# Optimization experiments

Measured on AMD Instinct MI355X. Metric: run time of the kernel, lower is better.

Reference implementation:

```python
"""Hybrid diffusion / flow-matching backbone: DEPTH layers over latent tokens with an un-noised context prefix.

Inputs:  x (BATCH, SEQ, D_MODEL) latent tokens on a row-major grid of width GRID_W,
         c (BATCH, D_MODEL) conditioning vector, ctx (BATCH, CTX_LEN, D_MODEL) context tokens,
         c_ctx (D_MODEL,) learned conditioning vector for context tokens, plus per-layer weights.
Output:  (BATCH, SEQ, D_MODEL) latent stream after DEPTH layers.

Each layer (same weights for context and latent tokens, adaLN modulation from SiLU(c) or SiLU(c_ctx)):
  1. macaron half-step SwiGLU FFN (residual weight 1/2, adaLN gate)
  2. parallel token mixers on one normalised input through ONE combined input projection:
       A: grouped-query attention, QK-RMSNorm, 2-D axial rotary (latent only), 128-query block sweep
       B: differential attention (two softmax maps, learned lambda, per-head RMSNorm, (1-lambda_init))
       C: Fourier mixing: real part of 2-D DFT over (positions, group channels) per channel group
     each branch -> D_MODEL, merged by per-channel sigmoid gates (one per branch), one output projection
  3. macaron half-step SwiGLU FFN
Latent queries attend in one softmax to all latent keys plus all context keys; context queries attend
only to context keys; the Fourier mixer treats context and latent as separate sequences.
"""
import math
import jax, jax.numpy as jnp
from jax import lax

D_MODEL = 1024
BATCH = 2
SEQ = 8192
DEPTH = 2

GRID_W = 64
CTX_LEN = 256
HEAD_DIM = 64
A_HEADS = 8
A_KV_HEADS = 2
A_GROUP = A_HEADS // A_KV_HEADS
B_HEADS = 4
B_V_DIM = 2 * HEAD_DIM
C_GROUPS = 4
C_GROUP_DIM = 128
N_BRANCH = 3
BRANCH_W = 512
A_Q_W = A_HEADS * HEAD_DIM
A_KV_W = A_KV_HEADS * HEAD_DIM
B_QK_W = B_HEADS * 2 * HEAD_DIM
B_V_W = B_HEADS * B_V_DIM
C_W = C_GROUPS * C_GROUP_DIM
GATE_W = N_BRANCH * D_MODEL
IN_W = A_Q_W + 2 * A_KV_W + 2 * B_QK_W + B_V_W + C_W + GATE_W
D_FF = ((8 * D_MODEL // 3 + 127) // 128) * 128
N_MOD = 9
Q_BLOCK = 128
ROPE_THETA = 10000.0
EPS = 1e-6


def rmsnorm(x, g):
    xf = x.astype(jnp.float32)
    y = xf * lax.rsqrt(jnp.mean(xf * xf, axis=-1, keepdims=True) + EPS)
    return (y * g.astype(jnp.float32)).astype(x.dtype)


def modulate(x, shift, scale):
    return x * (1 + scale[:, None, :]) + shift[:, None, :]


def swiglu(x, wi, wo):
    g, u = jnp.split(x @ wi, 2, axis=-1)
    return (jax.nn.silu(g) * u) @ wo


def ffn_half(h, m, k, g_norm, wi, wo):
    hn = modulate(rmsnorm(h, g_norm), m[3 * k], m[3 * k + 1])
    return h + 0.5 * m[3 * k + 2][:, None, :] * swiglu(hn, wi, wo)


def axial_rope(n_tok):
    rows = n_tok // GRID_W
    row = jnp.repeat(jnp.arange(rows, dtype=jnp.float32), GRID_W)
    col = jnp.tile(jnp.arange(GRID_W, dtype=jnp.float32), rows)
    n_freq = HEAD_DIM // 4
    inv = jnp.power(ROPE_THETA, -jnp.arange(n_freq, dtype=jnp.float32) / n_freq)
    ang = jnp.concatenate([row[:, None] * inv, col[:, None] * inv], axis=-1)
    return jnp.cos(ang), jnp.sin(ang)


def apply_rope(x, cos, sin):
    shp = (1, x.shape[1]) + (1,) * (x.ndim - 3) + (x.shape[-1] // 2,)
    cs = cos.reshape(shp).astype(x.dtype)
    sn = sin.reshape(shp).astype(x.dtype)
    x1, x2 = jnp.split(x, 2, axis=-1)
    return jnp.concatenate([x1 * cs - x2 * sn, x1 * sn + x2 * cs], axis=-1)


def split_projection(z):
    sizes = (A_Q_W, A_KV_W, A_KV_W, B_QK_W, B_QK_W, B_V_W, C_W)
    idx = []
    o = 0
    for s in sizes:
        o += s
        idx.append(o)
    return jnp.split(z, idx, axis=-1)


def project_tokens(hn, w_in, qk_g, cos, sin):
    bn, n = hn.shape[:2]
    qa, ka, va, qb, kb, vb, uc, gl = split_projection(hn @ w_in)
    qa = rmsnorm(qa.reshape(bn, n, A_KV_HEADS, A_GROUP, HEAD_DIM), qk_g[0])
    ka = rmsnorm(ka.reshape(bn, n, A_KV_HEADS, HEAD_DIM), qk_g[1])
    va = va.reshape(bn, n, A_KV_HEADS, HEAD_DIM)
    qb = rmsnorm(qb.reshape(bn, n, B_HEADS, 2, HEAD_DIM), qk_g[2])
    kb = rmsnorm(kb.reshape(bn, n, B_HEADS, 2, HEAD_DIM), qk_g[3])
    vb = vb.reshape(bn, n, B_HEADS, B_V_DIM)
    if cos is not None:
        qa = apply_rope(qa, cos, sin)
        ka = apply_rope(ka, cos, sin)
        qb = apply_rope(qb, cos, sin)
        kb = apply_rope(kb, cos, sin)
    uc = uc.reshape(bn, n, C_GROUPS, C_GROUP_DIM)
    return qa, ka, va, qb, kb, vb, uc, gl


def gqa_attend(q, k, v):
    s = jnp.einsum('bqhgd,bkhd->bhgqk', q.astype(jnp.float32) * HEAD_DIM ** -0.5, k.astype(jnp.float32))
    p = jax.nn.softmax(s, axis=-1)
    return jnp.einsum('bhgqk,bkhd->bqhgd', p.astype(v.dtype), v)


def diff_attend(q, k, v, lam):
    s = jnp.einsum('bqhmd,bkhmd->bhmqk', q.astype(jnp.float32) * HEAD_DIM ** -0.5, k.astype(jnp.float32))
    p = jax.nn.softmax(s, axis=-1)
    p = p[:, :, 0] - lam * p[:, :, 1]
    return jnp.einsum('bhqk,bkhe->bqhe', p.astype(v.dtype), v)


def sweep_query_blocks(fn, q):
    bn, s = q.shape[:2]
    nb = s // Q_BLOCK
    blocks = jnp.moveaxis(q.reshape((bn, nb, Q_BLOCK) + q.shape[2:]), 1, 0)
    out = jnp.moveaxis(lax.map(fn, blocks), 0, 1)
    return out.reshape((bn, s) + out.shape[3:])


def diff_lambda(lp, lam_init):
    lpf = lp.astype(jnp.float32)
    return jnp.exp(jnp.sum(lpf[0] * lpf[1])) - jnp.exp(jnp.sum(lpf[2] * lpf[3])) + lam_init


def fourier_mix(u):
    f = jnp.fft.fft2(u.astype(jnp.float32), axes=(1, 3), norm='ortho')
    return jnp.real(f).astype(u.dtype)


def merge_branches(ya, yb, yc, gl, w_branch, w_out):
    bn, n = ya.shape[:2]
    br = jnp.stack([ya.reshape(bn, n, BRANCH_W), yb.reshape(bn, n, BRANCH_W), yc.reshape(bn, n, BRANCH_W)], axis=2)
    proj = jnp.einsum('bnie,ied->bnid', br, w_branch)
    gates = jax.nn.sigmoid(gl.reshape(bn, n, N_BRANCH, D_MODEL))
    return jnp.sum(gates * proj, axis=2) @ w_out


def setup_inputs(seed: int = 0) -> dict:
    key = jax.random.key(seed)
    ks = jax.random.split(key, 16)
    f32 = jnp.float32
    d = D_MODEL
    x = jax.random.normal(ks[0], (BATCH, SEQ, d), f32)
    c = jax.random.normal(ks[1], (BATCH, d), f32)
    ctx = jax.random.normal(ks[2], (BATCH, CTX_LEN, d), f32)
    c_ctx = jax.random.normal(ks[3], (d,), f32)
    w_ada = jax.random.normal(ks[4], (DEPTH, d, N_MOD * d), f32) * (0.5 * d ** -0.5)
    b_ada = jax.random.normal(ks[5], (DEPTH, N_MOD * d), f32) * 0.02
    norm_g = 1.0 + 0.05 * jax.random.normal(ks[6], (DEPTH, 3, d), f32)
    ffn_wi = jax.random.normal(ks[7], (DEPTH, 2, d, 2 * D_FF), f32) * d ** -0.5
    ffn_wo = jax.random.normal(ks[8], (DEPTH, 2, D_FF, d), f32) * D_FF ** -0.5
    w_in = jax.random.normal(ks[9], (DEPTH, d, IN_W), f32) * d ** -0.5
    qk_g = 1.0 + 0.05 * jax.random.normal(ks[10], (DEPTH, 4, HEAD_DIM), f32)
    diff_lam = 0.1 * jax.random.normal(ks[11], (DEPTH, 4, HEAD_DIM), f32)
    diff_subln_g = 1.0 + 0.05 * jax.random.normal(ks[12], (DEPTH, B_V_DIM), f32)
    w_branch = jax.random.normal(ks[13], (DEPTH, N_BRANCH, BRANCH_W, d), f32) * BRANCH_W ** -0.5
    w_out = jax.random.normal(ks[14], (DEPTH, d, d), f32) * d ** -0.5
    return {"x": x, "c": c, "ctx": ctx, "c_ctx": c_ctx, "w_ada": w_ada, "b_ada": b_ada,
            "norm_g": norm_g, "ffn_wi": ffn_wi, "ffn_wo": ffn_wo, "w_in": w_in, "qk_g": qk_g,
            "diff_lam": diff_lam, "diff_subln_g": diff_subln_g, "w_branch": w_branch, "w_out": w_out}


def reference(x, c, ctx, c_ctx, w_ada, b_ada, norm_g, ffn_wi, ffn_wo, w_in, qk_g,
              diff_lam, diff_subln_g, w_branch, w_out):
    cos, sin = axial_rope(x.shape[1])
    h, hc = x, ctx
    for l in range(DEPTH):
        last = l == DEPTH - 1
        ml = jnp.split(jax.nn.silu(c) @ w_ada[l] + b_ada[l], N_MOD, axis=-1)
        mc = jnp.split(jax.nn.silu(c_ctx)[None] @ w_ada[l] + b_ada[l], N_MOD, axis=-1)

        h = ffn_half(h, ml, 0, norm_g[l, 0], ffn_wi[l, 0], ffn_wo[l, 0])
        hc = ffn_half(hc, mc, 0, norm_g[l, 0], ffn_wi[l, 0], ffn_wo[l, 0])

        hn = modulate(rmsnorm(h, norm_g[l, 1]), ml[3], ml[4])
        hcn = modulate(rmsnorm(hc, norm_g[l, 1]), mc[3], mc[4])
        qa, ka, va, qb, kb, vb, uc, gl = project_tokens(hn, w_in[l], qk_g[l], cos, sin)
        qa_c, ka_c, va_c, qb_c, kb_c, vb_c, uc_c, gl_c = project_tokens(hcn, w_in[l], qk_g[l], None, None)
        lam_init = 0.8 - 0.6 * math.exp(-0.3 * l)
        lam = diff_lambda(diff_lam[l], lam_init)

        ka_all = jnp.concatenate([ka_c, ka], axis=1)
        va_all = jnp.concatenate([va_c, va], axis=1)
        kb_all = jnp.concatenate([kb_c, kb], axis=1)
        vb_all = jnp.concatenate([vb_c, vb], axis=1)
        ya = sweep_query_blocks(lambda qblk: gqa_attend(qblk, ka_all, va_all), qa)
        yb = sweep_query_blocks(lambda qblk: diff_attend(qblk, kb_all, vb_all, lam), qb)
        yb = rmsnorm(yb, diff_subln_g[l]) * (1.0 - lam_init)
        yc = fourier_mix(uc)
        h = h + ml[5][:, None, :] * merge_branches(ya, yb, yc, gl, w_branch[l], w_out[l])

        if not last:
            ya_c = gqa_attend(qa_c, ka_c, va_c)
            yb_c = rmsnorm(diff_attend(qb_c, kb_c, vb_c, lam), diff_subln_g[l]) * (1.0 - lam_init)
            yc_c = fourier_mix(uc_c)
            hc = hc + mc[5][:, None, :] * merge_branches(ya_c, yb_c, yc_c, gl_c, w_branch[l], w_out[l])

        h = ffn_half(h, ml, 2, norm_g[l, 2], ffn_wi[l, 1], ffn_wo[l, 1])
        if not last:
            hc = ffn_half(hc, mc, 2, norm_g[l, 2], ffn_wi[l, 1], ffn_wo[l, 1])
    return h
```

## Files before the change

kernel.hip:

```cpp
#include <hip/hip_runtime.h>
#include <hip/hip_cooperative_groups.h>
#include <hip/hip_bf16.h>
#include <cstdio>
#include <cstdint>
#include <cmath>
namespace cg = cooperative_groups;

#define LAS __attribute__((address_space(3)))
constexpr int LDS_BYTES = 147456, MISC_OFF = 131072 + 320, WTAB_OFF = MISC_OFF + 128;
__device__ __forceinline__ int lane_id() { int l; asm volatile("v_mbcnt_lo_u32_b32 %0, -1, 0\n\tv_mbcnt_hi_u32_b32 %0, -1, %0" : "=&v"(l)); return l; }
__device__ __forceinline__ unsigned hw_slot() { return (unsigned)__builtin_amdgcn_s_getreg((5 << 11) | 4) & 63u; }
__device__ __forceinline__ int my_tid() {
    extern __shared__ __attribute__((aligned(16))) unsigned char lds_raw[];
    const int w = ((volatile LAS int*)((LAS unsigned char*)lds_raw + WTAB_OFF))[hw_slot()];
    return __builtin_amdgcn_readfirstlane(w) * 64 + lane_id();
}

namespace pg8 {
#define PG8_LAS __attribute__((address_space(3)))
typedef unsigned short bf16_t;
typedef short bf16x8 __attribute__((ext_vector_type(8)));
typedef float f32x4 __attribute__((ext_vector_type(4)));
typedef unsigned u32x4 __attribute__((ext_vector_type(4)));
constexpr int BM = 256, BK = 64, HALF = 128, HTB = HALF * BK * 2  , STAGE_BYTES = 8 * HTB, NXCD = 8, WGM = 8;
// ... 345 lines not shown
    for(int i=0;i<4;++i){const int row=i*8+(lane>>3),ch=lane&7; const u32x4 v=*(const u32x4*)(stg+row*64+ch*8); ATTN_STORE16(Ow+(long)row*ldo+ch*8,v);} }
  asm volatile("s_waitcnt lgkmcnt(0)\n\ts_barrier":::"memory");
  #undef DMA_K
  #undef DMA_V
  #undef CMASK
  #undef START
  #undef RESC
  #undef ROT
}
constexpr int ATTN_LDS_BYTES=LDS_BYTES;
#undef SBAR
#undef WAIT_BAR
}


constexpr int NWAVES = 8;
constexpr int DMODEL = 1024, NBATCH = 2, SEQL = 8192, CTXL = 256, RPB = SEQL + CTXL, MROWS = NBATCH * RPB, NLAYER = 2;
constexpr int DFF = 2816, NUP = 2 * DFF, INW = 5888, ZW = 5376, NMODV = 9, MODW = NMODV * DMODEL;
constexpr int ZQA = 0, ZKA = 512, ZVA = 640, ZQB = 768, ZKB = 1280, ZVB = 1792, ZGATE = 2304;
constexpr int TPB = RPB / 256;
constexpr float EPSN = 1e-6f;
constexpr int HN = 4096;

constexpr size_t MiB = 1u << 20, KiB = 1024;
constexpr size_t WS_CTL = 0, CTL_ZERO_BYTES = 64 * KiB;
constexpr size_t WS_MOD = 1 * MiB;
constexpr size_t WS_CAS256 = 1 * MiB + 512 * KiB;
constexpr size_t WS_HC = 2 * MiB;
constexpr size_t WS_WUP0 = 4 * MiB, WS_WDN0 = 15 * MiB, WS_WUP1 = 20 * MiB + 512 * KiB, WS_WDN1 = 31 * MiB + 512 * KiB;
constexpr size_t WS_WIN = 37 * MiB, WS_WC = 47 * MiB + 512 * KiB, WS_WBR = 48 * MiB + 512 * KiB, WS_WOUT = 51 * MiB + 512 * KiB;
constexpr size_t WS_HN = 54 * MiB;
constexpr size_t WS_Z = 87 * MiB;
constexpr size_t WS_T1T = 261 * MiB;
constexpr size_t WS_T2 = 278 * MiB;
constexpr size_t WS_PQ = 295 * MiB;
constexpr size_t WS_CAS = 311 * MiB;
constexpr size_t WS_ROPE = 343 * MiB;
constexpr size_t WS_END = 345 * MiB;
static_assert(WS_Z + (size_t)MROWS * ZW * 2 <= WS_T1T && WS_HN + (size_t)MROWS * DMODEL * 2 <= WS_Z && WS_WOUT + 2 * MiB <= WS_HN, "ws map");
constexpr int CW_BAR = 4096;
constexpr int CW_Q = 1024;


#define GAS __attribute__((address_space(1)))
typedef unsigned short bf16;
typedef unsigned v4u __attribute__((ext_vector_type(4)));
typedef float f32x4 __attribute__((ext_vector_type(4)));
#define LDS_WAIT() asm volatile("s_waitcnt lgkmcnt(0)" ::: "memory")

__device__ __forceinline__ float bf2f(unsigned v) { return __uint_as_float(v << 16); }
__device__ __forceinline__ float bflo(unsigned w) { return __uint_as_float(w << 16); }
__device__ __forceinline__ float bfhi(unsigned w) { return __uint_as_float(w & 0xffff0000u); }
__device__ __forceinline__ unsigned pk2(float lo, float hi) { return pg8::cvt_pk_bf16(lo, hi); }
__device__ __forceinline__ float fexp(float x) { return __builtin_amdgcn_exp2f(x * 1.4426950408889634f); }
__device__ __forceinline__ float sigm(float x) { return __builtin_amdgcn_rcpf(1.0f + fexp(-x)); }
__device__ __forceinline__ float siluf(float x) { return x * sigm(x); }
__device__ __forceinline__ float shfl_xor(float v, int o) { return __builtin_bit_cast(float, __builtin_amdgcn_ds_bpermute((lane_id() ^ o) << 2, __builtin_bit_cast(int, v))); }
__device__ __forceinline__ float wave_sum(float v) {
#pragma unroll
    for (int o = 1; o < 64; o <<= 1) v += shfl_xor(v, o);
    return v;
}

namespace pg8 {
struct EpiStore {
    static constexpr bool PERM = true, AFTER_DRAIN = false;
// ... 25 lines not shown
            for (int m = 0; m < 4; ++m) { const int row = row0 + ai * HALF + m * 16; bf16_t* rowp = H + (size_t)row * ldc + col0;
                const f32x4 g0 = acc[ai][0][m][0], g1 = acc[ai][0][m][1], u0 = acc[ai][1][m][0], u1 = acc[ai][1][m][1];
                u32x4 w; w.x = cvt_pk_bf16(siluf(g0[0]) * u0[0], siluf(g0[1]) * u0[1]); w.y = cvt_pk_bf16(siluf(g0[2]) * u0[2], siluf(g0[3]) * u0[3]);
                w.z = cvt_pk_bf16(siluf(g1[0]) * u1[0], siluf(g1[1]) * u1[1]); w.w = cvt_pk_bf16(siluf(g1[2]) * u1[2], siluf(g1[3]) * u1[3]);
                *(u32x4*)rowp = w; }
    }
};
template <bool ATOMIC> struct EpiResidT {
    static constexpr bool PERM = false, AFTER_DRAIN = false;
    const float* base_lat; const float* base_ctx; float* out_lat; float* out_ctx; const float* gate; float scale;
    __device__ __forceinline__ void operator()(const f32x4 (&acc)[2][2][4][2], const Unit& u, int wr, int wc, int fr_, int fq_) const {
        (void)fr_; (void)fq_; const int ln_ = lane_id(); const int fr = ln_ & 15, fq = ln_ >> 4;
        const int b = u.pm / 33, w = u.pm % 33; const int set = (w == 0) ? 2 : b;
        const size_t toff = (w == 0) ? (size_t)b * 256 * 1024 : ((size_t)b * 8192 + (size_t)(w - 1) * 256) * 1024;
        const float* base = ((w == 0) ? base_ctx : base_lat) + toff; float* out = ((w == 0) ? out_ctx : out_lat) + toff;
        const int frr = fr;
        const int col0 = u.pn * BM + wc * 32 + 4 * fq; const float* gp = gate + set * 9216 + col0;
#pragma unroll
        for (int bj = 0; bj < 2; ++bj)
#pragma unroll
            for (int n = 0; n < 2; ++n) { const f32x4 gv = *(const f32x4*)(gp + bj * HALF + n * 16) * scale;
#pragma unroll
                for (int ai = 0; ai < 2; ++ai) {
#pragma unroll
                    for (int m = 0; m < 4; ++m) { const unsigned off = (unsigned)(ai * HALF + wr * 64 + m * 16 + frr) * 1024u + (unsigned)(col0 + bj * HALF + n * 16);
                        if constexpr (ATOMIC) { float one = 1.0f; asm volatile("" : "+v"(one) :: "memory"); const f32x4 v = (gv * one) * acc[ai][bj][m][n]; __attribute__((address_space(1))) float* ap = (__attribute__((address_space(1))) float*)(out + off); (void)__builtin_amdgcn_global_atomic_fadd_f32(ap, v[0]); (void)__builtin_amdgcn_global_atomic_fadd_f32(ap + 1, v[1]); (void)__builtin_amdgcn_global_atomic_fadd_f32(ap + 2, v[2]); (void)__builtin_amdgcn_global_atomic_fadd_f32(ap + 3, v[3]); asm volatile("" ::: "memory"); }
                        else { const f32x4 bs = *(const f32x4*)(base + off); *(f32x4*)(out + off) = bs + gv * acc[ai][bj][m][n]; } }
                    asm volatile("" ::: "memory"); } }
    }
};
typedef EpiResidT<false> EpiResid;
struct EpiResidA {
    static constexpr bool PERM = false, AFTER_DRAIN = false;
    float* out_ctx; const float* gate; float scale;
    __device__ __forceinline__ void operator()(const f32x4 (&acc)[2][2][4][2], const Unit& u, int wr, int wc, int fr_, int fq_) const {
        (void)fr_; (void)fq_; const int ln_ = lane_id(); const int fr = ln_ & 15, fq = ln_ >> 4;
        const int frr = fr;
        const int col0 = u.pn * BM + wc * 32 + 4 * fq;
        __attribute__((address_space(1))) float* out = (__attribute__((address_space(1))) float*)(out_ctx + (size_t)(u.pm ? 1 : 0) * 256 * 1024) + (unsigned)((wr * 64 + frr) * 1024 + col0);
#pragma unroll
        for (int bj = 0; bj < 2; ++bj)
#pragma unroll
            for (int n = 0; n < 2; ++n) { const f32x4 gv = *(const f32x4*)(gate + col0 + bj * HALF + n * 16) * scale;
#pragma unroll
                for (int ai = 0; ai < 2; ++ai)
#pragma unroll
                    for (int m = 0; m < 4; ++m) { const f32x4 v = gv * acc[ai][bj][m][n]; __attribute__((address_space(1))) float* ap = out + (ai * HALF + m * 16) * 1024 + bj * HALF + n * 16;
                        (void)__builtin_amdgcn_global_atomic_fadd_f32(ap, v[0]); (void)__builtin_amdgcn_global_atomic_fadd_f32(ap + 1, v[1]); (void)__builtin_amdgcn_global_atomic_fadd_f32(ap + 2, v[2]); (void)__builtin_amdgcn_global_atomic_fadd_f32(ap + 3, v[3]); } }
    }
};
struct EpiMerge {
    static constexpr bool PERM = true, AFTER_DRAIN = false;
    const bf16_t* Z; bf16_t* Mo;
    __device__ __forceinline__ void operator()(const f32x4 (&acc)[2][2][4][2], const Unit& u, int wr, int wc, int fr_, int fq_) const {
        (void)fr_; (void)fq_; const int ln_ = lane_id(); const int fr = ln_ & 15, fq = ln_ >> 4;
        const int br = u.pn >> 2, ct = u.pn & 3;
        const int row0 = u.pm * BM + wr * 64 + fr, col0 = ct * BM + wc * 32 + 8 * fq;
#pragma unroll
        for (int ai = 0; ai < 2; ++ai)
#pragma unroll
            for (int m = 0; m < 4; ++m) { const int row = row0 + ai * HALF + m * 16; const bf16_t* gp = Z + (size_t)row * 5376 + 2304 + br * 1024 + col0; bf16_t* mp = Mo + (size_t)row * 1024 + col0;
#pragma unroll
                for (int bj = 0; bj < 2; ++bj) { const u32x4 gw = *(const u32x4*)(gp + bj * HALF); const f32x4 a0 = acc[ai][bj][m][0], a1 = acc[ai][bj][m][1];
                    float r0 = __uint_as_float(gw.x << 16) * a0[0], r1 = __uint_as_float(gw.x & 0xffff0000u) * a0[1], r2 = __uint_as_float(gw.y << 16) * a0[2], r3 = __uint_as_float(gw.y & 0xffff0000u) * a0[3];
                    float r4 = __uint_as_float(gw.z << 16) * a1[0], r5 = __uint_as_float(gw.z & 0xffff0000u) * a1[1], r6 = __uint_as_float(gw.w << 16) * a1[2], r7 = __uint_as_float(gw.w & 0xffff0000u) * a1[3];
                    if (br > 0) { const u32x4 ow = *(const u32x4*)(mp + bj * HALF);
                        r0 += __uint_as_float(ow.x << 16); r1 += __uint_as_float(ow.x & 0xffff0000u); r2 += __uint_as_float(ow.y << 16); r3 += __uint_as_float(ow.y & 0xffff0000u);
                        r4 += __uint_as_float(ow.z << 16); r5 += __uint_as_float(ow.z & 0xffff0000u); r6 += __uint_as_float(ow.w << 16); r7 += __uint_as_float(ow.w & 0xffff0000u); }
                    u32x4 w; w.x = cvt_pk_bf16(r0, r1); w.y = cvt_pk_bf16(r2, r3); w.z = cvt_pk_bf16(r4, r5); w.w = cvt_pk_bf16(r6, r7);
                    *(u32x4*)(mp + bj * HALF) = w; } }
    }
};
struct MergeOrder {
    int G, c, lat;
    __device__ bool next(int i, Unit& u) const { const int grp = (i / 3) * G + c; if (grp >= (lat ? 256 : 264)) return false; int pm = grp >> 2; if (lat) pm = pm + 1 + (pm >= 32); u.pm = pm; u.pn = (grp & 3) + 4 * (i % 3); return true; }
    __device__ __forceinline__ void a_ready(const Unit&) const {}
    __device__ __forceinline__ void done(const Unit&) const {}
    __device__ __forceinline__ size_t aoff(const Unit& u) const { const int br = u.pn >> 2; return (size_t)(br == 0 ? 0 : (br == 1 ? 768 : 1280)) * 2; }
    __device__ __forceinline__ size_t boff(const Unit&) const { return 0; }
};
struct LatOrder {
// ... 160 lines not shown
#pragma unroll
        for (int e = 0; e < 8; ++e) { const int idx = (k * (n0 + e)) & (HN - 1); float sn, co; sincospif((float)idx * (2.0f / HN), &sn, &co); v[e] = sn + co; }
        v4u o; o.x = pk2(v[0], v[1]); o.y = pk2(v[2], v[3]); o.z = pk2(v[4], v[5]); o.w = pk2(v[6], v[7]);
        *(v4u*)(WSP(bf16, WS_CAS) + (size_t)k * HN + n0) = o; }
    for (int it = t0; it < 256 * 256 / 8; it += NT_) { const int k = it >> 5, n0 = (it & 31) * 8; float v[8];
#pragma unroll
        for (int e = 0; e < 8; ++e) { const int idx = (k * (n0 + e)) & 255; float sn, co; sincospif((float)idx * (1.0f / 128.0f), &sn, &co); v[e] = sn + co; }
        v4u o; o.x = pk2(v[0], v[1]); o.y = pk2(v[2], v[3]); o.z = pk2(v[4], v[5]); o.w = pk2(v[6], v[7]);
        *(v4u*)(WSP(bf16, WS_CAS256) + (size_t)k * 256 + n0) = o; }
}
__device__ __forceinline__ void make_mod(Frame& F) {
    LAS float* red = (LAS float*)F.lds;
    for (int item = F.bid; item < 288; item += F.G) {
        const int l = item / 144, cb = item % 144;
        const int c4 = F.lane & 15, ks = F.lane >> 4, slice = F.wave * 4 + ks;
        const float* W = F.w_ada + (size_t)l * 1024 * MODW + cb * 64 + c4 * 4;
        f32x4 a0 = {0.f, 0.f, 0.f, 0.f}, a1 = a0, a2 = a0;
        for (int r = 0; r < 32; ++r) { const int k = slice * 32 + r; const f32x4 w = *(const f32x4*)(W + (size_t)k * MODW);
            const float s0 = siluf(F.c[k]), s1 = siluf(F.c[1024 + k]), s2 = siluf(F.cctx[k]); a0 += w * s0; a1 += w * s1; a2 += w * s2; }
#pragma unroll
        for (int q = 0; q < 4; ++q) { red[(slice * 3 + 0) * 64 + c4 * 4 + q] = a0[q]; red[(slice * 3 + 1) * 64 + c4 * 4 + q] = a1[q]; red[(slice * 3 + 2) * 64 + c4 * 4 + q] = a2[q]; }
        __syncthreads();
        if (F.tid < 192) { const int set = F.tid >> 6, col = F.tid & 63; float s = 0.f;
            for (int sl = 0; sl < 32; ++sl) s += red[(sl * 3 + set) * 64 + col];
            WSP(float, WS_MOD)[((size_t)l * 3 + set) * MODW + cb * 64 + col] = s + F.b_ada[(size_t)l * MODW + cb * 64 + col]; }
        __syncthreads();
    }
}
__device__ __forceinline__ const float* hrow_ptr(const float* lat, const float* ctxp, int row, int& set) {
    const int b = row / RPB, w = row % RPB;
    if (w < CTXL) { set = 2; return ctxp + ((size_t)b * CTXL + w) * 1024; }
    set = b; return lat + ((size_t)b * SEQL + (w - CTXL)) * 1024;
}
__device__ __forceinline__ void norm_mod(Frame& F, const float* lat, const float* ctxp, const float* g, const float* modl  , int ishift, float* copy_ctx = nullptr) {
    const int gw = F.bid * NWAVES + F.wave, NGW = F.G * NWAVES;
    for (int row = gw; row < MROWS; row += NGW) {
        int set; const float* hr = hrow_ptr(lat, ctxp, row, set);
        const float* sh = modl + (size_t)set * MODW + ishift * 1024; const float* sc = sh + 1024;
        f32x4 v[4]; float ss = 0.f;
#pragma unroll
        for (int j = 0; j < 4; ++j) { v[j] = *((const f32x4*)hr + F.lane + 64 * j); ss += (v[j][0] * v[j][0] + v[j][1] * v[j][1]) + (v[j][2] * v[j][2] + v[j][3] * v[j][3]); }
        const float rstd = 1.0f / sqrtf(wave_sum(ss) * (1.0f / 1024.0f) + EPSN);
        if (copy_ctx != nullptr && set == 2) { f32x4* cp = (f32x4*)(copy_ctx + (hr - ctxp)) + F.lane;
#pragma unroll
            for (int j = 0; j < 4; ++j) cp[64 * j] = v[j]; }
        unsigned long long* o8 = (unsigned long long*)(WSP(bf16, WS_HN) + (size_t)row * 1024) + F.lane;
#pragma unroll
        for (int j = 0; j < 4; ++j) { const f32x4 gg = *((const f32x4*)g + F.lane + 64 * j), s1 = *((const f32x4*)sc + F.lane + 64 * j), s0 = *((const f32x4*)sh + F.lane + 64 * j);
            const f32x4 y = v[j] * rstd * gg * (s1 + 1.0f) + s0;
            o8[64 * j] = (unsigned long long)pk2(y[0], y[1]) | ((unsigned long long)pk2(y[2], y[3]) << 32); }
    }
}
__device__ __forceinline__ void make_rope(Frame& F) {
    const int t0 = F.bid * 512 + F.tid, NT_ = F.G * 512;
    float* ct = WSP(float, WS_ROPE); float* st = ct + SEQL * 32;
    for (int it = t0; it < SEQL * 32; it += NT_) { const int s = it >> 5, i = it & 31;
        const float inv = exp2f(-(float)(i & 15) * (13.287712379549449f / 16.0f));
        const float pos = (float)((i < 16) ? (s >> 6) : (s & 63)); float sn, cs; sincosf(pos * inv, &sn, &cs); ct[it] = cs; st[it] = sn; }
}
__device__ __forceinline__ void qk_rope(Frame& F, int l) {
    const int gw = F.bid * NWAVES + F.wave, NGW = F.G * NWAVES;
    const float* qg = F.qk_g + (size_t)l * 256;
    const float* ct = WSP(float, WS_ROPE); const float* st = ct + SEQL * 32;
    for (int row = gw; row < MROWS; row += NGW) {
        const int w = row % RPB; bf16* zr = WSP(bf16, WS_Z) + (size_t)row * ZW;
#pragma unroll
        for (int pass = 0; pass < 2; ++pass) {
            const int q = pass * 64 + F.lane; const bool act = q < 104; const int hv = act ? (q >> 2) : 0, c = q & 3;
            int col, gsel; bool isq;
            if (hv < 8) { col = ZQA + hv * 64; gsel = 0; isq = true; } else if (hv < 10) { col = ZKA + (hv - 8) * 64; gsel = 1; isq = false; }
            else if (hv < 18) { col = ZQB + (hv - 10) * 64; gsel = 2; isq = true; } else { col = ZKB + (hv - 18) * 64; gsel = 3; isq = false; }
            const v4u lo = *(const v4u*)(zr + col + 8 * c), hi = *(const v4u*)(zr + col + 32 + 8 * c);
            float x1[8], x2[8];
            x1[0] = bflo(lo.x); x1[1] = bfhi(lo.x); x1[2] = bflo(lo.y); x1[3] = bfhi(lo.y); x1[4] = bflo(lo.z); x1[5] = bfhi(lo.z); x1[6] = bflo(lo.w); x1[7] = bfhi(lo.w);
// ... 44 lines not shown
    const bf16* OB = WSP(bf16, WS_HN); const bf16* T2 = WSP(bf16, WS_T2); bf16* Z = WSP(bf16, WS_Z);
    for (int row = gw; row < MROWS; row += NGW) {
        const int b = row / RPB, w = row % RPB;
        {
            const v4u a = *(const v4u*)(OB + (size_t)row * 1024 + F.lane * 8), c2 = *(const v4u*)(OB + (size_t)row * 1024 + 512 + F.lane * 8);
            float d[8];
            d[0] = bflo(a.x) - lam * bflo(c2.x); d[1] = bfhi(a.x) - lam * bfhi(c2.x); d[2] = bflo(a.y) - lam * bflo(c2.y); d[3] = bfhi(a.y) - lam * bfhi(c2.y);
            d[4] = bflo(a.z) - lam * bflo(c2.z); d[5] = bfhi(a.z) - lam * bfhi(c2.z); d[6] = bflo(a.w) - lam * bflo(c2.w); d[7] = bfhi(a.w) - lam * bfhi(c2.w);
            float ss = 0.f;
#pragma unroll
            for (int e = 0; e < 8; ++e) ss += d[e] * d[e];
#pragma unroll
            for (int o = 1; o < 16; o <<= 1) ss += shfl_xor(ss, o);
            const float rstd = 1.0f / sqrtf(ss * (1.0f / 128.0f) + EPSN);
            v4u o; o.x = pk2(d[0] * rstd * gsc[0], d[1] * rstd * gsc[1]); o.y = pk2(d[2] * rstd * gsc[2], d[3] * rstd * gsc[3]);
            o.z = pk2(d[4] * rstd * gsc[4], d[5] * rstd * gsc[5]); o.w = pk2(d[6] * rstd * gsc[6], d[7] * rstd * gsc[7]);
            *(v4u*)(Z + (size_t)row * ZW + ZQB + F.lane * 8) = o;
        }
        {
            int mrow; float sc;
            if (w < CTXL) { mrow = b * RPB + ((CTXL - w) & (CTXL - 1)); sc = 0.5f * 0.005524271728019903f; }
            else { const int s = w - CTXL; mrow = b * RPB + CTXL + ((SEQL - s) & (SEQL - 1)); sc = 1.0f / 2048.0f; }
            const int g = F.lane >> 4, j0 = (F.lane & 15) * 8;
            const bf16* rk = T2 + (size_t)row * 512 + g * 128; const v4u mv = *(const v4u*)(T2 + (size_t)mrow * 512 + g * 128 + j0);
            float r[8];
#pragma unroll
            for (int e = 0; e < 8; ++e) r[e] = bf2f(rk[(128 - (j0 + e)) & 127]);
            v4u o; o.x = pk2((r[0] + bflo(mv.x)) * sc, (r[1] + bfhi(mv.x)) * sc); o.y = pk2((r[2] + bflo(mv.y)) * sc, (r[3] + bfhi(mv.y)) * sc);
            o.z = pk2((r[4] + bflo(mv.z)) * sc, (r[5] + bfhi(mv.z)) * sc); o.w = pk2((r[6] + bflo(mv.w)) * sc, (r[7] + bfhi(mv.w)) * sc);
            *(v4u*)(Z + (size_t)row * ZW + ZKB + F.lane * 8) = o;
        }
    }
}
__device__ __forceinline__ void mixer_phase(Frame& F, int l) {
    constexpr int NHL = 128, NHC = 4, NAL = NBATCH * 24 * 32, NAC = NBATCH * 24;
    const int TOTAL = (l == NLAYER - 1) ? NHL + NAL : NHL + NAL + NHC + NAC;
    unsigned* qctr = F.ctl + CW_Q + 64 * l;
    bf16* Z = WSP(bf16, WS_Z);
    for (;;) {
        if (F.tid == 0) F.MISC[0] = __hip_atomic_fetch_add(qctr, 1u, __ATOMIC_RELAXED, __HIP_MEMORY_SCOPE_AGENT);
        __syncthreads();
        const int it = (int)F.MISC[0];
        __syncthreads();
        if (it >= TOTAL) break;
        if (it < NHL) {
            const int b = it >> 6, r = it & 63, par = r >> 5, r2 = r & 31;
            pg8::Gemm g{WSP(bf16, WS_CAS), WSP(bf16, WS_PQ) + (size_t)(b * 2 + par) * 512 * HN, HN, 512, HN, HN, HN};
            pg8::OneUnit S{r2 >> 1, r2 & 1};
            pg8::EpiStore E{WSP(bf16, WS_T2), 512, 1 << 30, b * RPB + CTXL + par, 2};
            pg8::gemm_phase<pg8::EpiStore, pg8::OneUnit, true, true, HN, HN, HN>(F.lds, g, S, E);
        } else if (it >= NHL + NAL && it < NHL + NAL + NHC) {
            const int r = it - NHL - NAL, b = r >> 1;
            pg8::Gemm g{WSP(bf16, WS_CAS256), WSP(bf16, WS_T1T) + (size_t)b * RPB, 256, 512, 256, 256, MROWS};
            pg8::OneUnit S{0, r & 1};
            pg8::EpiStore E{WSP(bf16, WS_T2), 512, 1 << 30, b * RPB, 1};
            pg8::gemm_phase<pg8::EpiStore, pg8::OneUnit, true, true, 256, 256, MROWS>(F.lds, g, S, E);
        } else {
            int r = it - NHL, b, hu, qrow, nt;
            if (r < NAL) { const int qb = r & 31; r >>= 5; hu = r % 24; b = r / 24; qrow = b * RPB + CTXL + qb * 256; nt = RPB / 64; }
            else { r -= NAL + NHC; hu = r % 24; b = r / 24; qrow = b * RPB; nt = CTXL / 64; }
            const bf16 *Qp, *Kp, *Vp; bf16* Op; int po;
            if (hu < 8) { Qp = Z + ZQA + hu * 64; Kp = Z + ZKA + (hu >> 2) * 64; Vp = Z + ZVA + (hu >> 2) * 64; Op = Z + ZQA + hu * 64; po = ZW; }
            else { const int j = hu - 8, h = j >> 2, mm = (j >> 1) & 1, vh = j & 1; Qp = Z + ZQB + (h * 2 + mm) * 64; Kp = Z + ZKB + (h * 2 + mm) * 64; Vp = Z + ZVB + h * 128 + vh * 64;
                   Op = WSP(bf16, WS_HN) + mm * 512 + h * 128 + vh * 64; po = 1024; }
            const size_t kv0 = (size_t)b * RPB;
            attn_body::attn_unit<8>((const attn_body::bf16*)(Qp + (size_t)qrow * ZW), ZW, (const attn_body::bf16*)(Kp + kv0 * ZW), ZW, (const attn_body::bf16*)(Vp + kv0 * ZW), ZW,
                                    (attn_body::bf16*)(Op + (size_t)qrow * po), po, nt, (char*)F.lds);
        }
    }
}

#ifndef MK_PER_PHASE
#define MK_PER_PHASE 0
#endif
constexpr int NPHASE = 1 + 13 * NLAYER;
struct Args { const float* in[15]; float* out; unsigned char* ws; int ph_lo, ph_hi; };
__device__ __forceinline__ void load_frame(Frame& F) {
    const __attribute__((address_space(4))) Args* a = (const __attribute__((address_space(4))) Args*)__builtin_amdgcn_kernarg_segment_ptr();
    asm volatile("" : "+s"(a));
    extern __shared__ __attribute__((aligned(16))) unsigned char lds_raw[];
    F.lds = (LAS unsigned char*)lds_raw; F.MISC = (volatile LAS unsigned*)(F.lds + MISC_OFF);
    int t = my_tid(); asm volatile("" : "+v"(t));
    F.tid = t; F.lane = t & 63; F.wave = __builtin_amdgcn_readfirstlane(t >> 6); F.G = gridDim.x; F.bid = blockIdx.x;
    F.x = a->in[0]; F.c = a->in[1]; F.ctx = a->in[2]; F.cctx = a->in[3]; F.w_ada = a->in[4]; F.b_ada = a->in[5]; F.norm_g = a->in[6]; F.ffn_wi = a->in[7];
    F.ffn_wo = a->in[8]; F.w_in = a->in[9]; F.qk_g = a->in[10]; F.diff_lam = a->in[11]; F.subln_g = a->in[12]; F.w_branch = a->in[13]; F.w_out = a->in[14];
    F.out = a->out; F.ws = a->ws; F.ctl = (unsigned*)(a->ws + WS_CTL);
}
#ifndef MK_MASK
#define MK_MASK 0xffffffffu
#endif
#define EN(j) (((MK_MASK) >> (j)) & 1u)
__device__ __forceinline__ void seam_barrier() {
    const __attribute__((address_space(4))) Args* a = (const __attribute__((address_space(4))) Args*)__builtin_amdgcn_kernarg_segment_ptr();
    asm volatile("" : "+s"(a));
    extern __shared__ __attribute__((aligned(16))) unsigned char lds_raw[];
    XcdBarrier b; b.bar = (unsigned*)(a->ws + WS_CTL) + CW_BAR; b.x = xb_xcc_id(); b.st = (volatile LAS unsigned*)((LAS unsigned char*)lds_raw + MISC_OFF) + 8;
    xcd_barrier(b);
}
#define LF() Frame F; load_frame(F); float* hlat = F.out; float* hctx = WSP(float, WS_HC); const float* modl = WSP(float, WS_MOD) + (size_t)l * 3 * MODW; const float* ng = F.norm_g + (size_t)l * 3 * 1024; \
    const float* slat = (l == 0) ? F.x : hlat; const float* sctx = (l == 0) ? F.ctx : hctx; (void)hlat; (void)hctx; (void)modl; (void)ng; (void)slat; (void)sctx
__global__ void __launch_bounds__(NWAVES * 64, 2) mk_fwd(Args args) {
    cg::grid_group grid = cg::this_grid();
    const int lo = args.ph_lo, hi = args.ph_hi;
    {
        extern __shared__ __attribute__((aligned(16))) unsigned char lds_raw[];
        volatile LAS unsigned* misc = (volatile LAS unsigned*)((LAS unsigned char*)lds_raw + MISC_OFF);
        const int t0 = threadIdx.x;
        if (t0 < 32) misc[t0] = 0u;
        if ((t0 & 63) == 0) ((volatile LAS int*)((LAS unsigned char*)lds_raw + WTAB_OFF))[hw_slot()] = t0 >> 6;
        __syncthreads();
        if (hi - lo > 1) (void)xcd_barrier_post((unsigned*)(args.ws + WS_CTL) + CW_BAR, misc + 8);
    }
#define IN(k) (lo <= (k) && (k) < hi)
#define SEAM(k) do { if (IN(k) && IN((k) + 1)) { if ((k) == 0) grid.sync(); else seam_barrier(); } } while (0)
    if (EN(0) && IN(0)) { const int l = 0; LF(); make_mod(F); convert_weights(F, 0); make_cas(F); make_rope(F); }
    SEAM(0);
    for (int l = 0; l < NLAYER; ++l) {
        const int p0 = 1 + 13 * l;
        if (EN(1) && IN(p0 + 0)) { LF(); if (l > 0) convert_weights(F, l); norm_mod(F, slat, sctx, ng, modl, 0, (l == 0) ? hctx : nullptr); }
        SEAM(p0 + 0);
        if (EN(2) && IN(p0 + 1)) { LF(); pg8::Gemm g{WSP(bf16, WS_HN), WSP(bf16, WS_WUP0), MROWS, NUP, 1024, 1024, 1024}; pg8::StaticOrder S; S.init(MROWS, NUP, F.G, F.bid);
            pg8::EpiSwiGLU E{WSP(bf16, WS_Z), DFF}; pg8::gemm_phase<pg8::EpiSwiGLU, pg8::StaticOrder, true, true, 1024, 1024, 1024>(F.lds, g, S, E); }
        SEAM(p0 + 1);
        if (EN(3) && IN(p0 + 2)) { LF();
            { pg8::Gemm g{WSP(bf16, WS_Z), WSP(bf16, WS_WDN0), MROWS, 1024, DFF, DFF, DFF}; pg8::LatOrder S; S.init(1024, F.G, F.bid);
              pg8::EpiResid E{slat, sctx, hlat, hctx, modl + 2 * 1024, 0.5f}; pg8::gemm_phase<pg8::EpiResid, pg8::LatOrder, true, true, DFF, DFF, DFF>(F.lds, g, S, E); }
            { pg8::Gemm g{WSP(bf16, WS_Z), WSP(bf16, WS_WDN0), MROWS, 1024, 256, DFF, DFF}; pg8::CtxSplit S{F.G, F.G - 1 - F.bid, DFF / 256};
              pg8::EpiResidA E{hctx, modl + 2 * MODW + 2 * 1024, 0.5f}; pg8::gemm_phase<pg8::EpiResidA, pg8::CtxSplit, true, true, 256, DFF, DFF>(F.lds, g, S, E); } }
        SEAM(p0 + 2);
        if (EN(4) && IN(p0 + 3)) { LF(); norm_mod(F, hlat, hctx, ng + 1024, modl, 3); }
        SEAM(p0 + 3);
        if (EN(5) && IN(p0 + 4)) { LF();
            { pg8::Gemm g{WSP(bf16, WS_HN), WSP(bf16, WS_WIN), MROWS, ZW, 1024, 1024, 1024}; pg8::StaticOrder S; S.init(MROWS, ZW, F.G, F.bid);
              pg8::EpiStore E{WSP(bf16, WS_Z), ZW, ZGATE, 0, 1}; pg8::gemm_phase<pg8::EpiStore, pg8::StaticOrder, true, true, 1024, 1024, 1024>(F.lds, g, S, E); }
            { pg8::Gemm g{WSP(bf16, WS_WC), WSP(bf16, WS_HN), 512, MROWS, 1024, 1024, 1024}; pg8::StaticOrder S; S.init(512, MROWS, F.G, F.G - 1 - F.bid);
              pg8::EpiStore E{WSP(bf16, WS_T1T), MROWS, 1 << 30, 0, 1}; pg8::gemm_phase<pg8::EpiStore, pg8::StaticOrder, true, true, 1024, 1024, 1024>(F.lds, g, S, E); }
        }
        SEAM(p0 + 4);
        if (EN(6) && IN(p0 + 5)) { LF(); qk_rope(F, l); make_pq(F); }
        SEAM(p0 + 5);
        if (EN(7) && IN(p0 + 6)) { LF(); mixer_phase(F, l); }
        SEAM(p0 + 6);
        if (EN(8) && IN(p0 + 7)) { LF(); post_mix(F, l); }
        SEAM(p0 + 7);
        if (EN(9) && IN(p0 + 8)) { LF(); pg8::Gemm g{WSP(bf16, WS_Z), WSP(bf16, WS_WBR), MROWS, 3072, 512, ZW, 512}; pg8::MergeOrder S{F.G, F.bid, l == NLAYER - 1};
            pg8::EpiMerge E{WSP(bf16, WS_Z), WSP(bf16, WS_HN)}; pg8::gemm_phase<pg8::EpiMerge, pg8::MergeOrder, true, true, 512, ZW, 512>(F.lds, g, S, E); }
        SEAM(p0 + 8);
        if (EN(10) && IN(p0 + 9)) { LF();
            { pg8::Gemm g{WSP(bf16, WS_HN), WSP(bf16, WS_WOUT), MROWS, 1024, 1024, 1024, 1024}; pg8::LatOrder S; S.init(1024, F.G, F.bid);
              pg8::EpiResid E{hlat, hctx, hlat, hctx, modl + 5 * 1024, 1.0f}; pg8::gemm_phase<pg8::EpiResid, pg8::LatOrder, true, true, 1024, 1024, 1024>(F.lds, g, S, E); }
            if (l < NLAYER - 1) { pg8::Gemm g{WSP(bf16, WS_HN), WSP(bf16, WS_WOUT), MROWS, 1024, 256, 1024, 1024}; pg8::CtxSplit S{F.G, F.G - 1 - F.bid, 4};
              pg8::EpiResidA E{hctx, modl + 2 * MODW + 5 * 1024, 1.0f}; pg8::gemm_phase<pg8::EpiResidA, pg8::CtxSplit, true, true, 256, 1024, 1024>(F.lds, g, S, E); } }
        SEAM(p0 + 9);
        if (EN(11) && IN(p0 + 10)) { LF(); norm_mod(F, hlat, hctx, ng + 2048, modl, 6); }
        SEAM(p0 + 10);
        if (EN(12) && IN(p0 + 11)) { LF(); pg8::Gemm g{WSP(bf16, WS_HN), WSP(bf16, WS_WUP1), MROWS, NUP, 1024, 1024, 1024}; pg8::StaticOrder S; S.init(MROWS, NUP, F.G, F.bid);
            pg8::EpiSwiGLU E{WSP(bf16, WS_Z), DFF}; pg8::gemm_phase<pg8::EpiSwiGLU, pg8::StaticOrder, true, true, 1024, 1024, 1024>(F.lds, g, S, E); }
        SEAM(p0 + 11);
        if (EN(13) && IN(p0 + 12)) { LF();
            { pg8::Gemm g{WSP(bf16, WS_Z), WSP(bf16, WS_WDN1), MROWS, 1024, DFF, DFF, DFF}; pg8::LatOrder S; S.init(1024, F.G, F.bid);
              pg8::EpiResid E{hlat, hctx, hlat, hctx, modl + 8 * 1024, 0.5f}; pg8::gemm_phase<pg8::EpiResid, pg8::LatOrder, true, true, DFF, DFF, DFF>(F.lds, g, S, E); }
            if (l < NLAYER - 1) { pg8::Gemm g{WSP(bf16, WS_Z), WSP(bf16, WS_WDN1), MROWS, 1024, 256, DFF, DFF}; pg8::CtxSplit S{F.G, F.G - 1 - F.bid, DFF / 256};
              pg8::EpiResidA E{hctx, modl + 2 * MODW + 8 * 1024, 0.5f}; pg8::gemm_phase<pg8::EpiResidA, pg8::CtxSplit, true, true, 256, DFF, DFF>(F.lds, g, S, E); } }
        SEAM(p0 + 12);
    }
#undef IN
#undef SEAM
}

extern "C" void kernel_launch(void* const* d_in, const int* in_sizes, int n_in, void* d_out, int out_size, void* d_ws, size_t ws_size, hipStream_t stream) {
    static int grid = 0;
    if (grid == 0) {
        if (n_in != 15 || ws_size < WS_END) { fprintf(stderr, "kernel_launch: need 15 inputs and >= %zu bytes of workspace; got n_in %d, ws %zu\n", (size_t)WS_END, n_in, ws_size); grid = -1; return; }
        int dev = 0, cus = 0, per_cu = 0;
        if (hipGetDevice(&dev) != hipSuccess || hipDeviceGetAttribute(&cus, hipDeviceAttributeMultiprocessorCount, dev) != hipSuccess) { grid = -1; return; }
        if (hipFuncSetAttribute((const void*)mk_fwd, hipFuncAttributeMaxDynamicSharedMemorySize, LDS_BYTES) != hipSuccess) { fprintf(stderr, "kernel_launch: hipFuncSetAttribute failed\n"); grid = -1; return; }
        if (hipOccupancyMaxActiveBlocksPerMultiprocessor(&per_cu, (const void*)mk_fwd, NWAVES * 64, LDS_BYTES) != hipSuccess || per_cu < 1) { fprintf(stderr, "kernel_launch: occupancy query says %d\n", per_cu); per_cu = 1; }
        (void)hipGetLastError();
        grid = cus * per_cu;
    }
    if (grid < 0) return;
    (void)hipMemsetAsync((char*)d_ws + WS_CTL, 0, CTL_ZERO_BYTES, stream);
    Args a{};
    for (int i = 0; i < 15; ++i) a.in[i] = (const float*)d_in[i];
    a.out = (float*)d_out; a.ws = (unsigned char*)d_ws;
#if MK_PER_PHASE
    for (int p = 0; p < NPHASE; ++p) { a.ph_lo = p; a.ph_hi = p + 1; hipLaunchKernelGGL(mk_fwd, dim3(grid), dim3(NWAVES * 64), LDS_BYTES, stream, a); }
#else
    a.ph_lo = 0; a.ph_hi = NPHASE;
    void* kargs[] = {&a};
    hipError_t e = hipLaunchCooperativeKernel((const void*)mk_fwd, dim3(grid), dim3(NWAVES * 64), kargs, LDS_BYTES, stream);
    if (e != hipSuccess) fprintf(stderr, "kernel_launch: cooperative launch failed: %s (grid %d)\n", hipGetErrorString(e), grid);
#endif
}
```

Measured before the change: 4.748 ms.

## Replace context split-K atomic adds with partial buffers reduced in norm_mod

The context-row split-K GEMM epilogues no longer use float atomic adds into hctx; each K-split writes its gated partial into a separate buffer in the workspace. The following norm_mod sums these partials into the context residual before normalising and writes it back. This is meant to remove atomic contention and traffic on the context rows, at the cost of extra partial-buffer memory traffic and a reduction pass. It also adds compile-time duplication and probe hooks (MK_DUP) for timing experiments, off by default, and the first seam barrier now uses grid.sync only when lo<0.

```diff
diff --git a/kernel.hip b/kernel.hip
--- a/kernel.hip
+++ b/kernel.hip
@@ -401,6 +401,7 @@
 constexpr size_t WS_HN = 54 * MiB;
 constexpr size_t WS_Z = 87 * MiB;
 constexpr size_t WS_T1T = 261 * MiB;
+constexpr size_t WS_PART = WS_T1T;
 constexpr size_t WS_T2 = 278 * MiB;
 constexpr size_t WS_PQ = 295 * MiB;
 constexpr size_t WS_CAS = 311 * MiB;
@@ -492,21 +493,20 @@
 typedef EpiResidT<false> EpiResid;
 struct EpiResidA {
     static constexpr bool PERM = false, AFTER_DRAIN = false;
-    float* out_ctx; const float* gate; float scale;
+    float* part; const float* gate; float scale;
     __device__ __forceinline__ void operator()(const f32x4 (&acc)[2][2][4][2], const Unit& u, int wr, int wc, int fr_, int fq_) const {
         (void)fr_; (void)fq_; const int ln_ = lane_id(); const int fr = ln_ & 15, fq = ln_ >> 4;
-        const int frr = fr;
         const int col0 = u.pn * BM + wc * 32 + 4 * fq;
-        __attribute__((address_space(1))) float* out = (__attribute__((address_space(1))) float*)(out_ctx + (size_t)(u.pm ? 1 : 0) * 256 * 1024) + (unsigned)((wr * 64 + frr) * 1024 + col0);
+        float* out = part + ((size_t)u.kp * 512 + (u.pm ? 256 : 0)) * 1024 + (unsigned)((wr * 64 + fr) * 1024 + col0);
 #pragma unroll
         for (int bj = 0; bj < 2; ++bj)
 #pragma unroll
             for (int n = 0; n < 2; ++n) { const f32x4 gv = *(const f32x4*)(gate + col0 + bj * HALF + n * 16) * scale;
 #pragma unroll
-                for (int ai = 0; ai < 2; ++ai)
-#pragma unroll
-                    for (int m = 0; m < 4; ++m) { const f32x4 v = gv * acc[ai][bj][m][n]; __attribute__((address_space(1))) float* ap = out + (ai * HALF + m * 16) * 1024 + bj * HALF + n * 16;
-                        (void)__builtin_amdgcn_global_atomic_fadd_f32(ap, v[0]); (void)__builtin_amdgcn_global_atomic_fadd_f32(ap + 1, v[1]); (void)__builtin_amdgcn_global_atomic_fadd_f32(ap + 2, v[2]); (void)__builtin_amdgcn_global_atomic_fadd_f32(ap + 3, v[3]); } }
+                for (int ai = 0; ai < 2; ++ai) {
+#pragma unroll
+                    for (int m = 0; m < 4; ++m) *(f32x4*)(out + (ai * HALF + m * 16) * 1024 + bj * HALF + n * 16) = gv * acc[ai][bj][m][n];
+                    asm volatile("" ::: "memory"); } }
     }
 };
 struct EpiMerge {
@@ -733,14 +733,20 @@
     if (w < CTXL) { set = 2; return ctxp + ((size_t)b * CTXL + w) * 1024; }
     set = b; return lat + ((size_t)b * SEQL + (w - CTXL)) * 1024;
 }
-__device__ __forceinline__ void norm_mod(Frame& F, const float* lat, const float* ctxp, const float* g, const float* modl  , int ishift, float* copy_ctx = nullptr) {
+__device__ __forceinline__ void norm_mod(Frame& F, const float* lat, const float* ctxp, const float* g, const float* modl  , int ishift, float* copy_ctx, const float* parts, int nparts) {
     const int gw = F.bid * NWAVES + F.wave, NGW = F.G * NWAVES;
     for (int row = gw; row < MROWS; row += NGW) {
         int set; const float* hr = hrow_ptr(lat, ctxp, row, set);
         const float* sh = modl + (size_t)set * MODW + ishift * 1024; const float* sc = sh + 1024;
         f32x4 v[4]; float ss = 0.f;
 #pragma unroll
-        for (int j = 0; j < 4; ++j) { v[j] = *((const f32x4*)hr + F.lane + 64 * j); ss += (v[j][0] * v[j][0] + v[j][1] * v[j][1]) + (v[j][2] * v[j][2] + v[j][3] * v[j][3]); }
+        for (int j = 0; j < 4; ++j) v[j] = *((const f32x4*)hr + F.lane + 64 * j);
+        if (set == 2 && parts != nullptr) { const float* pr = parts + (hr - ctxp);
+            for (int p = 0; p < nparts; ++p) {
+#pragma unroll
+                for (int j = 0; j < 4; ++j) v[j] += *((const f32x4*)(pr + (size_t)p * 512 * 1024) + F.lane + 64 * j); } }
+#pragma unroll
+        for (int j = 0; j < 4; ++j) ss += (v[j][0] * v[j][0] + v[j][1] * v[j][1]) + (v[j][2] * v[j][2] + v[j][3] * v[j][3]);
         const float rstd = 1.0f / sqrtf(wave_sum(ss) * (1.0f / 1024.0f) + EPSN);
         if (copy_ctx != nullptr && set == 2) { f32x4* cp = (f32x4*)(copy_ctx + (hr - ctxp)) + F.lane;
 #pragma unroll
@@ -851,10 +857,10 @@
         }
     }
 }
-__device__ __forceinline__ void mixer_phase(Frame& F, int l) {
+template <bool PROBE> __device__ __forceinline__ void mixer_phase(Frame& F, int l) {
     constexpr int NHL = 128, NHC = 4, NAL = NBATCH * 24 * 32, NAC = NBATCH * 24;
-    const int TOTAL = (l == NLAYER - 1) ? NHL + NAL : NHL + NAL + NHC + NAC;
-    unsigned* qctr = F.ctl + CW_Q + 64 * l;
+    const int TOTAL = PROBE ? NHL + NBATCH * 16 * 32 : ((l == NLAYER - 1) ? NHL + NAL : NHL + NAL + NHC + NAC);
+    unsigned* qctr = F.ctl + CW_Q + 64 * l + (PROBE ? 32 : 0);
     bf16* Z = WSP(bf16, WS_Z);
     for (;;) {
         if (F.tid == 0) F.MISC[0] = __hip_atomic_fetch_add(qctr, 1u, __ATOMIC_RELAXED, __HIP_MEMORY_SCOPE_AGENT);
@@ -876,7 +882,8 @@
             pg8::gemm_phase<pg8::EpiStore, pg8::OneUnit, true, true, 256, 256, MROWS>(F.lds, g, S, E);
         } else {
             int r = it - NHL, b, hu, qrow, nt;
-            if (r < NAL) { const int qb = r & 31; r >>= 5; hu = r % 24; b = r / 24; qrow = b * RPB + CTXL + qb * 256; nt = RPB / 64; }
+            if (PROBE) { const int qb = r & 31; r >>= 5; hu = 8 + (r & 15); b = r >> 4; qrow = b * RPB + CTXL + qb * 256; nt = RPB / 64; }
+            else if (r < NAL) { const int qb = r & 31; r >>= 5; hu = r % 24; b = r / 24; qrow = b * RPB + CTXL + qb * 256; nt = RPB / 64; }
             else { r -= NAL + NHC; hu = r % 24; b = r / 24; qrow = b * RPB; nt = CTXL / 64; }
             const bf16 *Qp, *Kp, *Vp; bf16* Op; int po;
             if (hu < 8) { Qp = Z + ZQA + hu * 64; Kp = Z + ZKA + (hu >> 2) * 64; Vp = Z + ZVA + (hu >> 2) * 64; Op = Z + ZQA + hu * 64; po = ZW; }
@@ -909,6 +916,10 @@
 #define MK_MASK 0xffffffffu
 #endif
 #define EN(j) (((MK_MASK) >> (j)) & 1u)
+#ifndef MK_DUP
+#define MK_DUP 0
+#endif
+#define DUP(b) for (int rep_ = 0; rep_ < (((MK_DUP) >> (b)) & 1) + 1; ++rep_)
 __device__ __forceinline__ void seam_barrier() {
     const __attribute__((address_space(4))) Args* a = (const __attribute__((address_space(4))) Args*)__builtin_amdgcn_kernarg_segment_ptr();
     asm volatile("" : "+s"(a));
@@ -931,56 +942,57 @@
         if (hi - lo > 1) (void)xcd_barrier_post((unsigned*)(args.ws + WS_CTL) + CW_BAR, misc + 8);
     }
 #define IN(k) (lo <= (k) && (k) < hi)
-#define SEAM(k) do { if (IN(k) && IN((k) + 1)) { if ((k) == 0) grid.sync(); else seam_barrier(); } } while (0)
-    if (EN(0) && IN(0)) { const int l = 0; LF(); make_mod(F); convert_weights(F, 0); make_cas(F); make_rope(F); }
+    if (lo < 0) grid.sync();
+#define SEAM(k) do { if (IN(k) && IN((k) + 1)) { seam_barrier(); } } while (0)
+    if (EN(0) && IN(0)) { const int l = 0; LF(); DUP(4) { make_mod(F); convert_weights(F, 0); make_cas(F); make_rope(F); } }
     SEAM(0);
     for (int l = 0; l < NLAYER; ++l) {
         const int p0 = 1 + 13 * l;
-        if (EN(1) && IN(p0 + 0)) { LF(); if (l > 0) convert_weights(F, l); norm_mod(F, slat, sctx, ng, modl, 0, (l == 0) ? hctx : nullptr); }
+        if (EN(1) && IN(p0 + 0)) { LF(); if (l > 0) DUP(4) convert_weights(F, l); norm_mod(F, slat, sctx, ng, modl, 0, hctx, (l == 0) ? nullptr : WSP(float, WS_PART), DFF / 256); }
         SEAM(p0 + 0);
         if (EN(2) && IN(p0 + 1)) { LF(); pg8::Gemm g{WSP(bf16, WS_HN), WSP(bf16, WS_WUP0), MROWS, NUP, 1024, 1024, 1024}; pg8::StaticOrder S; S.init(MROWS, NUP, F.G, F.bid);
-            pg8::EpiSwiGLU E{WSP(bf16, WS_Z), DFF}; pg8::gemm_phase<pg8::EpiSwiGLU, pg8::StaticOrder, true, true, 1024, 1024, 1024>(F.lds, g, S, E); }
+            pg8::EpiSwiGLU E{WSP(bf16, WS_Z), DFF}; DUP(1) pg8::gemm_phase<pg8::EpiSwiGLU, pg8::StaticOrder, true, true, 1024, 1024, 1024>(F.lds, g, S, E); }
         SEAM(p0 + 1);
         if (EN(3) && IN(p0 + 2)) { LF();
             { pg8::Gemm g{WSP(bf16, WS_Z), WSP(bf16, WS_WDN0), MROWS, 1024, DFF, DFF, DFF}; pg8::LatOrder S; S.init(1024, F.G, F.bid);
-              pg8::EpiResid E{slat, sctx, hlat, hctx, modl + 2 * 1024, 0.5f}; pg8::gemm_phase<pg8::EpiResid, pg8::LatOrder, true, true, DFF, DFF, DFF>(F.lds, g, S, E); }
+              pg8::EpiResid E{slat, sctx, hlat, hctx, modl + 2 * 1024, 0.5f}; for (int rep_ = 0; rep_ < ((((MK_DUP) >> 7) & 1) && l == 0 ? 4 : 1); ++rep_) pg8::gemm_phase<pg8::EpiResid, pg8::LatOrder, true, true, DFF, DFF, DFF>(F.lds, g, S, E); }
             { pg8::Gemm g{WSP(bf16, WS_Z), WSP(bf16, WS_WDN0), MROWS, 1024, 256, DFF, DFF}; pg8::CtxSplit S{F.G, F.G - 1 - F.bid, DFF / 256};
-              pg8::EpiResidA E{hctx, modl + 2 * MODW + 2 * 1024, 0.5f}; pg8::gemm_phase<pg8::EpiResidA, pg8::CtxSplit, true, true, 256, DFF, DFF>(F.lds, g, S, E); } }
+              pg8::EpiResidA E{WSP(float, WS_PART), modl + 2 * MODW + 2 * 1024, 0.5f}; pg8::gemm_phase<pg8::EpiResidA, pg8::CtxSplit, true, true, 256, DFF, DFF>(F.lds, g, S, E); } }
         SEAM(p0 + 2);
-        if (EN(4) && IN(p0 + 3)) { LF(); norm_mod(F, hlat, hctx, ng + 1024, modl, 3); }
+        if (EN(4) && IN(p0 + 3)) { LF(); norm_mod(F, hlat, hctx, ng + 1024, modl, 3, hctx, WSP(float, WS_PART), DFF / 256); }
         SEAM(p0 + 3);
         if (EN(5) && IN(p0 + 4)) { LF();
             { pg8::Gemm g{WSP(bf16, WS_HN), WSP(bf16, WS_WIN), MROWS, ZW, 1024, 1024, 1024}; pg8::StaticOrder S; S.init(MROWS, ZW, F.G, F.bid);
-              pg8::EpiStore E{WSP(bf16, WS_Z), ZW, ZGATE, 0, 1}; pg8::gemm_phase<pg8::EpiStore, pg8::StaticOrder, true, true, 1024, 1024, 1024>(F.lds, g, S, E); }
+              pg8::EpiStore E{WSP(bf16, WS_Z), ZW, ZGATE, 0, 1}; DUP(5) pg8::gemm_phase<pg8::EpiStore, pg8::StaticOrder, true, true, 1024, 1024, 1024>(F.lds, g, S, E); }
             { pg8::Gemm g{WSP(bf16, WS_WC), WSP(bf16, WS_HN), 512, MROWS, 1024, 1024, 1024}; pg8::StaticOrder S; S.init(512, MROWS, F.G, F.G - 1 - F.bid);
-              pg8::EpiStore E{WSP(bf16, WS_T1T), MROWS, 1 << 30, 0, 1}; pg8::gemm_phase<pg8::EpiStore, pg8::StaticOrder, true, true, 1024, 1024, 1024>(F.lds, g, S, E); }
+              pg8::EpiStore E{WSP(bf16, WS_T1T), MROWS, 1 << 30, 0, 1}; DUP(5) pg8::gemm_phase<pg8::EpiStore, pg8::StaticOrder, true, true, 1024, 1024, 1024>(F.lds, g, S, E); }
         }
         SEAM(p0 + 4);
         if (EN(6) && IN(p0 + 5)) { LF(); qk_rope(F, l); make_pq(F); }
         SEAM(p0 + 5);
-        if (EN(7) && IN(p0 + 6)) { LF(); mixer_phase(F, l); }
+        if (EN(7) && IN(p0 + 6)) { LF(); mixer_phase<false>(F, l); if ((MK_DUP) & 8) mixer_phase<true>(F, l); }
         SEAM(p0 + 6);
         if (EN(8) && IN(p0 + 7)) { LF(); post_mix(F, l); }
         SEAM(p0 + 7);
         if (EN(9) && IN(p0 + 8)) { LF(); pg8::Gemm g{WSP(bf16, WS_Z), WSP(bf16, WS_WBR), MROWS, 3072, 512, ZW, 512}; pg8::MergeOrder S{F.G, F.bid, l == NLAYER - 1};
-            pg8::EpiMerge E{WSP(bf16, WS_Z), WSP(bf16, WS_HN)}; pg8::gemm_phase<pg8::EpiMerge, pg8::MergeOrder, true, true, 512, ZW, 512>(F.lds, g, S, E); }
+            pg8::EpiMerge E{WSP(bf16, WS_Z), WSP(bf16, WS_HN)}; DUP(6) pg8::gemm_phase<pg8::EpiMerge, pg8::MergeOrder, true, true, 512, ZW, 512>(F.lds, g, S, E); }
         SEAM(p0 + 8);
         if (EN(10) && IN(p0 + 9)) { LF();
             { pg8::Gemm g{WSP(bf16, WS_HN), WSP(bf16, WS_WOUT), MROWS, 1024, 1024, 1024, 1024}; pg8::LatOrder S; S.init(1024, F.G, F.bid);
               pg8::EpiResid E{hlat, hctx, hlat, hctx, modl + 5 * 1024, 1.0f}; pg8::gemm_phase<pg8::EpiResid, pg8::LatOrder, true, true, 1024, 1024, 1024>(F.lds, g, S, E); }
             if (l < NLAYER - 1) { pg8::Gemm g{WSP(bf16, WS_HN), WSP(bf16, WS_WOUT), MROWS, 1024, 256, 1024, 1024}; pg8::CtxSplit S{F.G, F.G - 1 - F.bid, 4};
-              pg8::EpiResidA E{hctx, modl + 2 * MODW + 5 * 1024, 1.0f}; pg8::gemm_phase<pg8::EpiResidA, pg8::CtxSplit, true, true, 256, 1024, 1024>(F.lds, g, S, E); } }
+              pg8::EpiResidA E{WSP(float, WS_PART), modl + 2 * MODW + 5 * 1024, 1.0f}; pg8::gemm_phase<pg8::EpiResidA, pg8::CtxSplit, true, true, 256, 1024, 1024>(F.lds, g, S, E); } }
         SEAM(p0 + 9);
-        if (EN(11) && IN(p0 + 10)) { LF(); norm_mod(F, hlat, hctx, ng + 2048, modl, 6); }
+        if (EN(11) && IN(p0 + 10)) { LF(); norm_mod(F, hlat, hctx, ng + 2048, modl, 6, (l == 0) ? hctx : nullptr, (l == 0) ? WSP(float, WS_PART) : nullptr, 4); }
         SEAM(p0 + 10);
         if (EN(12) && IN(p0 + 11)) { LF(); pg8::Gemm g{WSP(bf16, WS_HN), WSP(bf16, WS_WUP1), MROWS, NUP, 1024, 1024, 1024}; pg8::StaticOrder S; S.init(MROWS, NUP, F.G, F.bid);
-            pg8::EpiSwiGLU E{WSP(bf16, WS_Z), DFF}; pg8::gemm_phase<pg8::EpiSwiGLU, pg8::StaticOrder, true, true, 1024, 1024, 1024>(F.lds, g, S, E); }
+            pg8::EpiSwiGLU E{WSP(bf16, WS_Z), DFF}; DUP(1) pg8::gemm_phase<pg8::EpiSwiGLU, pg8::StaticOrder, true, true, 1024, 1024, 1024>(F.lds, g, S, E); }
         SEAM(p0 + 11);
         if (EN(13) && IN(p0 + 12)) { LF();
             { pg8::Gemm g{WSP(bf16, WS_Z), WSP(bf16, WS_WDN1), MROWS, 1024, DFF, DFF, DFF}; pg8::LatOrder S; S.init(1024, F.G, F.bid);
               pg8::EpiResid E{hlat, hctx, hlat, hctx, modl + 8 * 1024, 0.5f}; pg8::gemm_phase<pg8::EpiResid, pg8::LatOrder, true, true, DFF, DFF, DFF>(F.lds, g, S, E); }
             if (l < NLAYER - 1) { pg8::Gemm g{WSP(bf16, WS_Z), WSP(bf16, WS_WDN1), MROWS, 1024, 256, DFF, DFF}; pg8::CtxSplit S{F.G, F.G - 1 - F.bid, DFF / 256};
-              pg8::EpiResidA E{hctx, modl + 2 * MODW + 8 * 1024, 0.5f}; pg8::gemm_phase<pg8::EpiResidA, pg8::CtxSplit, true, true, 256, DFF, DFF>(F.lds, g, S, E); } }
+              pg8::EpiResidA E{WSP(float, WS_PART), modl + 2 * MODW + 8 * 1024, 0.5f}; pg8::gemm_phase<pg8::EpiResidA, pg8::CtxSplit, true, true, 256, DFF, DFF>(F.lds, g, S, E); } }
         SEAM(p0 + 12);
     }
 #undef IN
```

After: 4.617 ms. 1.03x faster.
